# Performance work log

Hardware: AMD Instinct MI355X
Metric: run time of the kernel (lower is better)

## Reference

```python
"""Hybrid interleaved decoder trunk: sliding-window GQA with attention sinks (even layers) and
RWKV-7 time mixing (odd layers), each a gated Mamba-style widened branch, with Gemma-3n-style
per-layer input embeddings.

Inputs:
  x: (BATCH, SEQ, D_MODEL) residual stream
  p: (DEPTH, BATCH, SEQ, PLE_DIM) per-layer input embeddings
Output: (BATCH, SEQ, D_MODEL)
"""
import jax, jax.numpy as jnp
from jax import lax

D_MODEL = 1024
BATCH = 8
SEQ = 4096
DEPTH = 2

HEAD_DIM = 64
N_Q_HEADS = D_MODEL // HEAD_DIM
N_KV_HEADS = 4
GQA_GROUP = N_Q_HEADS // N_KV_HEADS
ATT_WIDTH = N_Q_HEADS * HEAD_DIM
KV_WIDTH = N_KV_HEADS * HEAD_DIM
ATT_IN = 2 * ATT_WIDTH + 2 * KV_WIDTH
WINDOW = 128
BLOCK = 128
ROPE_THETA = 10000.0
MASK_VALUE = -1e30

RWKV_HEAD = 64
RWKV_HEADS = D_MODEL // RWKV_HEAD
RWKV_WIDTH = RWKV_HEADS * RWKV_HEAD
DECAY_LORA = 64
AAA_LORA = 64
N_LERP = 6
GN_EPS = 64e-5

PLE_DIM = 256
NORM_EPS = 1e-6
N_ATTN_LAYERS = (DEPTH + 1) // 2
N_RWKV_LAYERS = DEPTH // 2


def rms_norm(x, g):
    xf = x.astype(jnp.float32)
    y = xf * lax.rsqrt(jnp.mean(xf * xf, axis=-1, keepdims=True) + NORM_EPS)
    return (y * g.astype(jnp.float32)).astype(x.dtype)


def rope(x, pos):
    half = HEAD_DIM // 2
    inv = ROPE_THETA ** (-jnp.arange(half, dtype=jnp.float32) / half)
    ang = pos.astype(jnp.float32)[:, None] * inv[None, :]
    cos = jnp.cos(ang)[None, :, None, :]
    sin = jnp.sin(ang)[None, :, None, :]
    xf = x.astype(jnp.float32)
    x1, x2 = xf[..., :half], xf[..., half:]
    out = jnp.concatenate([x1 * cos - x2 * sin, x2 * cos + x1 * sin], axis=-1)
    return out.astype(x.dtype)


def swa_sink_mixer(h, w_in, b_in, sinks, w_out):
    B, T, _ = h.shape
    nb = T // BLOCK
    proj = h @ w_in + b_in
    q, k, v, z = jnp.split(proj, [ATT_WIDTH, ATT_WIDTH + KV_WIDTH, ATT_WIDTH + 2 * KV_WIDTH], axis=-1)
    pos = jnp.arange(T)
    q = rope(q.reshape(B, T, N_Q_HEADS, HEAD_DIM), pos)
    k = rope(k.reshape(B, T, N_KV_HEADS, HEAD_DIM), pos)
    v = v.reshape(B, T, N_KV_HEADS, HEAD_DIM)
    qb = q.reshape(B, nb, BLOCK, N_KV_HEADS, GQA_GROUP, HEAD_DIM)
    kb = k.reshape(B, nb, BLOCK, N_KV_HEADS, HEAD_DIM)
    vb = v.reshape(B, nb, BLOCK, N_KV_HEADS, HEAD_DIM)
    pad = ((0, 0), (1, 0), (0, 0), (0, 0), (0, 0))
    kw = jnp.concatenate([jnp.pad(kb, pad)[:, :-1], kb], axis=2)
    vw = jnp.concatenate([jnp.pad(vb, pad)[:, :-1], vb], axis=2)
    s = jnp.einsum('bnqkgd,bnskd->bnkgqs', qb, kw).astype(jnp.float32) * (HEAD_DIM ** -0.5)
    qi = jnp.arange(BLOCK)[:, None] + BLOCK
    si = jnp.arange(2 * BLOCK)[None, :]
    diff = qi - si
    band = (diff >= 0) & (diff < WINDOW)
    has_prev = (jnp.arange(nb)[:, None] > 0) | (jnp.arange(2 * BLOCK)[None, :] >= BLOCK)
    mask = band[None, :, :] & has_prev[:, None, :]
    s = jnp.where(mask[None, :, None, None, :, :], s, MASK_VALUE)
    sink = jnp.broadcast_to(sinks.astype(jnp.float32).reshape(N_KV_HEADS, GQA_GROUP)[None, None, :, :, None, None],
                            s.shape[:-1] + (1,))
    probs = jax.nn.softmax(jnp.concatenate([s, sink], axis=-1), axis=-1)[..., :-1]
    o = jnp.einsum('bnkgqs,bnskd->bnqkgd', probs.astype(vw.dtype), vw).reshape(B, T, ATT_WIDTH)
    return (o * jax.nn.silu(z)) @ w_out


def rwkv7_mixer(h, mu, w_in, w0, w1, w2, a0, a1, a2, k_k, k_a, r_k, gn_g, gn_b, w_out):
    B, T, C = h.shape
    H, N = RWKV_HEADS, RWKV_HEAD
    xx = jnp.pad(h, ((0, 0), (1, 0), (0, 0)))[:, :-1] - h
    xs = h[None] + xx[None] * mu[:, None, None, :]
    proj = jnp.einsum('cbtd,dce->cbte', xs[:4], w_in.reshape(C, 4, RWKV_WIDTH))
    r, k, v, z = proj[0], proj[1], proj[2], proj[3]
    xw, xa = xs[4], xs[5]
    w = -jax.nn.softplus(-(w0 + jnp.tanh(xw @ w1) @ w2)) - 0.5
    decay = jnp.exp(-jnp.exp(w.astype(jnp.float32)))
    a = jax.nn.sigmoid(a0 + (xa @ a1) @ a2)
    r4 = r.reshape(B, T, H, N).astype(jnp.float32)
    k4 = k.reshape(B, T, H, N).astype(jnp.float32)
    v4 = v.reshape(B, T, H, N).astype(jnp.float32)
    a4 = a.reshape(B, T, H, N).astype(jnp.float32)
    d4 = decay.reshape(B, T, H, N)
    kk = k4 * k_k.reshape(H, N).astype(jnp.float32)
    kk = kk / jnp.maximum(jnp.sqrt(jnp.sum(kk * kk, axis=-1, keepdims=True)), 1e-12)
    k4 = k4 * (1.0 + (a4 - 1.0) * k_a.reshape(H, N).astype(jnp.float32))

    def step(S, inp):
        r_t, d_t, k_t, v_t, kk_t, a_t = inp
        sa = jnp.einsum('bhvk,bhk->bhv', S, -kk_t)
        S = S * d_t[:, :, None, :] + sa[..., None] * (kk_t * a_t)[:, :, None, :] + v_t[..., None] * k_t[:, :, None, :]
        y = jnp.einsum('bhvk,bhk->bhv', S, r_t)
        return S, y

    seq_in = tuple(jnp.swapaxes(t, 0, 1) for t in (r4, d4, k4, v4, kk, a4))
    S0 = jnp.zeros((B, H, N, N), jnp.float32)
    _, ys = lax.scan(step, S0, seq_in)
    y = jnp.swapaxes(ys, 0, 1)
    mean = jnp.mean(y, axis=-1, keepdims=True)
    var = jnp.mean(jnp.square(y - mean), axis=-1, keepdims=True)
    y = ((y - mean) * lax.rsqrt(var + GN_EPS)).reshape(B, T, C) * gn_g.astype(jnp.float32) + gn_b.astype(jnp.float32)
    bonus = jnp.sum(r4 * k4 * r_k.astype(jnp.float32), axis=-1, keepdims=True) * v4
    y = (y + bonus.reshape(B, T, C)).astype(h.dtype)
    return (y * jax.nn.silu(z)) @ w_out


def setup_inputs(seed: int = 0) -> dict:
    key = jax.random.key(seed)
    ks = jax.random.split(key, 32)
    f = jnp.float32
    nA, nR = N_ATTN_LAYERS, N_RWKV_LAYERS
    C = D_MODEL

    def nrm(k, shape, scale):
        return jax.random.normal(k, shape, f) * scale

    return {
        'x': jax.random.normal(ks[0], (BATCH, SEQ, C), f),
        'p': jax.random.normal(ks[1], (DEPTH, BATCH, SEQ, PLE_DIM), f),
        'norm_g': 1.0 + nrm(ks[2], (DEPTH, C), 0.02),
        'attn_w_in': nrm(ks[3], (nA, C, ATT_IN), C ** -0.5),
        'attn_b_in': nrm(ks[4], (nA, ATT_IN), 0.02),
        'attn_sinks': nrm(ks[5], (nA, N_Q_HEADS), 0.5),
        'attn_w_out': nrm(ks[6], (nA, ATT_WIDTH, C), ATT_WIDTH ** -0.5),
        'rwkv_mu': jax.random.uniform(ks[7], (nR, N_LERP, C), f),
        'rwkv_w_in': nrm(ks[8], (nR, C, 4 * RWKV_WIDTH), C ** -0.5),
        'rwkv_w0': -2.0 + nrm(ks[9], (nR, RWKV_WIDTH), 1.0),
        'rwkv_w1': nrm(ks[10], (nR, C, DECAY_LORA), C ** -0.5),
        'rwkv_w2': nrm(ks[11], (nR, DECAY_LORA, RWKV_WIDTH), 0.1 * DECAY_LORA ** -0.5),
        'rwkv_a0': nrm(ks[12], (nR, RWKV_WIDTH), 0.1),
        'rwkv_a1': nrm(ks[13], (nR, C, AAA_LORA), C ** -0.5),
        'rwkv_a2': nrm(ks[14], (nR, AAA_LORA, RWKV_WIDTH), AAA_LORA ** -0.5),
        'rwkv_k_k': 0.85 + nrm(ks[15], (nR, RWKV_WIDTH), 0.05),
        'rwkv_k_a': 1.0 + nrm(ks[16], (nR, RWKV_WIDTH), 0.05),
        'rwkv_r_k': nrm(ks[17], (nR, RWKV_HEADS, RWKV_HEAD), 0.1),
        'rwkv_gn_g': 1.0 + nrm(ks[18], (nR, RWKV_WIDTH), 0.02),
        'rwkv_gn_b': nrm(ks[19], (nR, RWKV_WIDTH), 0.02),
        'rwkv_w_out': nrm(ks[20], (nR, RWKV_WIDTH, C), RWKV_WIDTH ** -0.5),
        'ple_w_proj': nrm(ks[21], (DEPTH, PLE_DIM, C), PLE_DIM ** -0.5),
        'ple_w_gate': nrm(ks[22], (DEPTH, C, C), C ** -0.5),
        'final_norm_g': 1.0 + nrm(ks[23], (C,), 0.02),
    }


def reference(x, p, norm_g, attn_w_in, attn_b_in, attn_sinks, attn_w_out,
              rwkv_mu, rwkv_w_in, rwkv_w0, rwkv_w1, rwkv_w2, rwkv_a0, rwkv_a1, rwkv_a2,
              rwkv_k_k, rwkv_k_a, rwkv_r_k, rwkv_gn_g, rwkv_gn_b, rwkv_w_out,
              ple_w_proj, ple_w_gate, final_norm_g):
    h = x
    for i in range(DEPTH):
        hn = rms_norm(h, norm_g[i])
        j = i // 2
        if i % 2 == 0:
            m = swa_sink_mixer(hn, attn_w_in[j], attn_b_in[j], attn_sinks[j], attn_w_out[j])
        else:
            m = rwkv7_mixer(hn, rwkv_mu[j], rwkv_w_in[j], rwkv_w0[j], rwkv_w1[j], rwkv_w2[j],
                            rwkv_a0[j], rwkv_a1[j], rwkv_a2[j], rwkv_k_k[j], rwkv_k_a[j], rwkv_r_k[j],
                            rwkv_gn_g[j], rwkv_gn_b[j], rwkv_w_out[j])
        h = h + m
        h = h + jax.nn.sigmoid(h @ ple_w_gate[i]) * (p[i] @ ple_w_proj[i])
    return rms_norm(h, final_norm_g)
```

## Files before the change

### kernel.hip

```cpp
#include <hip/hip_runtime.h>
#include <hip/hip_cooperative_groups.h>
#include <cstdio>
#include <cstdint>
namespace cg = cooperative_groups;
namespace pg8 {
#define PG8_LAS __attribute__((address_space(3)))
typedef unsigned short bf16_t;
typedef short bf16x8 __attribute__((ext_vector_type(8)));
typedef float f32x4 __attribute__((ext_vector_type(4)));
typedef unsigned u32x4 __attribute__((ext_vector_type(4)));
constexpr int BM = 256, BK = 64, HALF = 128, HTB = HALF * BK * 2  , STAGE_BYTES = 8 * HTB, NXCD = 8, WGM = 8;

__host__ __device__ __forceinline__ int lds_byte(int r, int c) { const int st = (r >> 4) * 2 + (c >> 5), rr = r & 15, cc = c & 31, ob = rr * 64 + cc * 2; return st * 1024 + (ob ^ (((ob >> 9) & 1) << 5)); }
__host__ __device__ __forceinline__ void stage_rc(int b, int& R, int& C) { const int st = b / 1024, sb = b % 1024, swz = sb ^ (((sb >> 9) & 1) << 5); R = (st >> 1) * 16 + swz / 64; C = (st & 1) * 32 + (swz % 64) / 2; }
__host__ __device__ __forceinline__ int perm32(int rho) { const int n = rho >> 4, i = rho & 15; return 8 * (i >> 2) + 4 * n + (i & 3); }

struct Unit { int pm, pn; };
struct Gemm { const bf16_t* A; const bf16_t* Bt; int M, N, K; const bf16_t* A2 = nullptr; int nsplit = 1 << 30;
    __host__ __device__ __forceinline__ const bf16_t* asel(int pn) const { return pn < nsplit ? A : A2; } };

struct StaticOrder {
    int nM, nN, nwg, G, c;
    __host__ __device__ void init(int M, int N, int G_, int c_) { nM = M / BM; nN = N / BM; nwg = nM * nN; G = G_; c = c_; }
    __host__ __device__ bool next(int i, Unit& u) const {
// ... 495 lines not shown
        __syncthreads();
#pragma unroll
        for (int i = 0; i < 4; ++i) {
            const int c = tid + 512 * i, key = c >> 3, ch = c & 7;
            const u32x4 kv = pkv[i], vv = pvv[i];
            *(LAS u32x4*)(Kl + key * KP + ch * 16) = kv;
            LAS unsigned short* vp = (LAS unsigned short*)(Vt + (ch * 8) * VP + ((key ^ (ch << 2)) * 2));
            vp[0 * (VP / 2)] = (unsigned short)(vv.x & 0xffffu); vp[1 * (VP / 2)] = (unsigned short)(vv.x >> 16);
            vp[2 * (VP / 2)] = (unsigned short)(vv.y & 0xffffu); vp[3 * (VP / 2)] = (unsigned short)(vv.y >> 16);
            vp[4 * (VP / 2)] = (unsigned short)(vv.z & 0xffffu); vp[5 * (VP / 2)] = (unsigned short)(vv.z >> 16);
            vp[6 * (VP / 2)] = (unsigned short)(vv.w & 0xffffu); vp[7 * (VP / 2)] = (unsigned short)(vv.w >> 16);
        }
        if (unit + G < 1024) ATT_LOAD(unit + G);
        __syncthreads();
        const int g = wave >> 1, qh = wave & 1, h = kvh * 4 + g;
        const float sink2 = sinks[h] * 1.4426950408889634f;
        for (int mt = 0; mt < 4; ++mt) {
            const int qo0 = qh * 64 + mt * 16;
            const size_t row = (size_t)(b * T + n * 128 + qo0 + fr);
            const bf16_t* qp = QKVZ + row * ATT_IN + h * 64 + fq * 8;
            const bf16x8 q0 = *(const bf16x8*)qp, q1 = *(const bf16x8*)(qp + 32);
            const int kt0 = (qh * 4 + mt) < 6 ? (qh * 4 + mt) : 6;
            f32x4 s[10];
#pragma unroll
            for (int kt = 0; kt < 10; ++kt) {
                const LAS unsigned char* kp = Kl + ((kt0 + kt) * 16 + fr) * KP + fq * 16;
                const bf16x8 k0 = *(const LAS bf16x8*)kp, k1 = *(const LAS bf16x8*)(kp + 64);
                f32x4 acc = (f32x4){0.f, 0.f, 0.f, 0.f};
                acc = __builtin_amdgcn_mfma_f32_16x16x32_bf16(k0, q0, acc, 0, 0, 0);
                acc = __builtin_amdgcn_mfma_f32_16x16x32_bf16(k1, q1, acc, 0, 0, 0);
                s[kt] = acc;
            }
            const int qi = 128 + qo0 + fr;
            float mx = sink2;
#pragma unroll
            for (int kt = 0; kt < 10; ++kt)
#pragma unroll
                for (int r = 0; r < 4; ++r) { const int si = (kt0 + kt) * 16 + 4 * fq + r, df = qi - si; const bool ok = (df >= 0) && (df < 128) && (n > 0 || si >= 128);
                    const float v = ok ? s[kt][r] : -1e30f; s[kt][r] = v; mx = fmaxf(mx, v); }
            mx = fmaxf(mx, __shfl_xor(mx, 16)); mx = fmaxf(mx, __shfl_xor(mx, 32));
            float sum = 0.f;
#pragma unroll
            for (int kt = 0; kt < 10; ++kt)
#pragma unroll
                for (int r = 0; r < 4; ++r) { const float p = __builtin_amdgcn_exp2f(s[kt][r] - mx); s[kt][r] = p; sum += p; }
            sum += __shfl_xor(sum, 16); sum += __shfl_xor(sum, 32);
            sum += __builtin_amdgcn_exp2f(sink2 - mx);
            const float inv = 1.0f / sum;
            f32x4 o[4];
#pragma unroll
            for (int dt = 0; dt < 4; ++dt) o[dt] = (f32x4){0.f, 0.f, 0.f, 0.f};
#pragma unroll
            for (int kk = 0; kk < 5; ++kk) {
                const u32x4 pw = pack8(s[2 * kk], s[2 * kk + 1]);
                const bf16x8 pf = __builtin_bit_cast(bf16x8, pw);
#pragma unroll
                for (int dt = 0; dt < 4; ++dt) {
                    const int d = dt * 16 + fr, sw = ((d >> 3) & 7) << 2, keyA = 16 * (kt0 + 2 * kk) + 4 * fq, keyB = keyA + 16;
                    const u32x2 va = *(const LAS u32x2*)(Vt + d * VP + ((keyA ^ sw) * 2)), vb = *(const LAS u32x2*)(Vt + d * VP + ((keyB ^ sw) * 2));
                    const u32x4 vw = (u32x4){va.x, va.y, vb.x, vb.y};
                    o[dt] = __builtin_amdgcn_mfma_f32_16x16x32_bf16(__builtin_bit_cast(bf16x8, vw), pf, o[dt], 0, 0, 0);
                }
            }
            const bf16_t* zp = QKVZ + row * ATT_IN + 1536 + h * 64 + 4 * fq;
            bf16_t* op = OG + row * D + h * 64 + 4 * fq;
#pragma unroll
            for (int dt = 0; dt < 4; ++dt) {
                const u32x2 zw = *(const u32x2*)(zp + dt * 16);
                const float z0 = bflo(zw.x), z1 = bfhi(zw.x), z2 = bflo(zw.y), z3 = bfhi(zw.y);
                const float r0 = o[dt][0] * inv * z0 * fsigmoid(z0), r1 = o[dt][1] * inv * z1 * fsigmoid(z1), r2 = o[dt][2] * inv * z2 * fsigmoid(z2), r3 = o[dt][3] * inv * z3 * fsigmoid(z3);
                u32x2 w; w.x = cvt_pk_bf16(r0, r1); w.y = cvt_pk_bf16(r2, r3);
                *(u32x2*)(op + dt * 16) = w;
            }
        }
    }
}
template <int ROUND>
__device__ __forceinline__ void lerp_phase(const bf16_t* H1, const float* g1, const float* mu, bf16_t* HN, bf16_t* XS0, bf16_t* XS1, int G, int bid, int tid) {
    const int wave = __builtin_amdgcn_readfirstlane(tid >> 6), lane = tid & 63;
    const int gw = bid * NWAVES + wave, NGW = G * NWAVES;
    const float* mu0 = mu + (ROUND == 0 ? 0 : 2) * 1024; const float* mu1 = mu0 + 1024;
    f32x4 gq[4], m0q[4], m1q[4];
#pragma unroll
    for (int q = 0; q < 4; ++q) { const int col = (q >> 1) * 512 + lane * 8 + 4 * (q & 1); gq[q] = *(const f32x4*)(g1 + col); m0q[q] = *(const f32x4*)(mu0 + col); m1q[q] = *(const f32x4*)(mu1 + col); }
    u32x4 rc_[2], rp_[2];
#define LERP_LOAD(mm) do { const bool hp_ = ((mm) & (T - 1)) != 0; _Pragma("unroll") for (int j = 0; j < 2; ++j) { const size_t off_ = (size_t)(mm) * D + j * 512 + lane * 8; \
        rc_[j] = *(const u32x4*)(H1 + off_); rp_[j] = hp_ ? *(const u32x4*)(H1 + off_ - D) : (u32x4){0u, 0u, 0u, 0u}; } } while (0)
    if (gw < M) LERP_LOAD(gw);
    for (int m = gw; m < M; m += NGW) {
        f32x4 c[4], p[4];
        float sc = 0.f, sp = 0.f;
#pragma unroll
        for (int j = 0; j < 2; ++j) { unpack8(rc_[j], c[2 * j], c[2 * j + 1]); unpack8(rp_[j], p[2 * j], p[2 * j + 1]); }
        if (m + NGW < M) LERP_LOAD(m + NGW);
#pragma unroll
        for (int q = 0; q < 4; ++q) { sc += (c[q].x * c[q].x + c[q].y * c[q].y) + (c[q].z * c[q].z + c[q].w * c[q].w); sp += (p[q].x * p[q].x + p[q].y * p[q].y) + (p[q].z * p[q].z + p[q].w * p[q].w); }
        const float rc = 1.0f / sqrtf(wave_sum(sc) * (1.0f / D) + 1e-6f), rp = 1.0f / sqrtf(wave_sum(sp) * (1.0f / D) + 1e-6f);
#pragma unroll
        for (int j = 0; j < 2; ++j) {
            const int col = j * 512 + lane * 8; const size_t off = (size_t)m * D + col;
            f32x4 hn[2], xx[2], o0[2], o1[2];
#pragma unroll
            for (int e = 0; e < 2; ++e) {
                const f32x4 gv = gq[2 * j + e];
                hn[e] = c[2 * j + e] * rc * gv; xx[e] = p[2 * j + e] * rp * gv - hn[e];
                o0[e] = hn[e] + xx[e] * m0q[2 * j + e];
                o1[e] = hn[e] + xx[e] * m1q[2 * j + e];
            }
            if (ROUND == 0) *(u32x4*)(HN + off) = pack8(hn[0], hn[1]);
            *(u32x4*)(XS0 + off) = pack8(o0[0], o0[1]);
            *(u32x4*)(XS1 + off) = pack8(o1[0], o1[1]);
        }
    }
}
__device__ __forceinline__ void lora_mid_phase(const bf16_t* L, bf16_t* A2, int G, int bid, int tid) {
    const int gt = bid * NTHR + tid, NGT = G * NTHR;
    for (int i = gt; i < M * 16; i += NGT) {
        const int m = i >> 4, ch = i & 15, isA = ch >> 3, c8 = (ch & 7) * 8;
        const bool hasprev = (m & (T - 1)) != 0;
        f32x4 u0, u1, v0 = (f32x4){0.f, 0.f, 0.f, 0.f}, v1 = v0;
        unpack8(*(const u32x4*)(L + (size_t)m * 256 + isA * 128 + c8), u0, u1);
        if (hasprev) unpack8(*(const u32x4*)(L + (size_t)(m - 1) * 256 + isA * 128 + 64 + c8), v0, v1);
        u0 += v0; u1 += v1;
        if (!isA) {
#pragma unroll
            for (int e = 0; e < 4; ++e) { u0[e] = tanhf(u0[e]); u1[e] = tanhf(u1[e]); }
        }
        *(u32x4*)(A2 + (size_t)m * 128 + ch * 8) = pack8(u0, u1);
    }
}
#ifndef MK_SCAN_CHUNKED
#define MK_SCAN_CHUNKED 1
#endif
#if MK_SCAN_CHUNKED
typedef __bf16 ck_bf16x2_t __attribute__((ext_vector_type(2)));
__device__ __forceinline__ unsigned ck_cvt(float lo, float hi) { const f32x2 v = {lo, hi}; return __builtin_bit_cast(unsigned, __builtin_convertvector(v, ck_bf16x2_t)); }
constexpr int CK_RP = 144;
constexpr int CK_TP = 40;
constexpr int CK_ABAR = 0, CK_RBAR = 2304, CK_BTIL = 4608, CK_KTIL = 6912;
constexpr int CK_BT_T = 9216, CK_KT_T = 11776;
constexpr int CK_VT = 14336;
constexpr int CK_GAM = 15616;
constexpr int CK_BUF = 15872;
constexpr int CK_LD = 2 * CK_BUF;
constexpr int CK_PRIV = CK_LD + 2 * 4096;
constexpr int CK_PRIV_SZ = 2560;
__device__ __forceinline__ bf16x8 ck_ld2(const LAS unsigned char* p, int off2) {
    const u32x2 a = *(const LAS u32x2*)p, b = *(const LAS u32x2*)(p + off2); return __builtin_bit_cast(bf16x8, (u32x4){a.x, a.y, b.x, b.y}); }
__device__ __forceinline__ bf16x8 ck_ld1(const LAS unsigned char* p) {
    const u32x2 a = *(const LAS u32x2*)p; return __builtin_bit_cast(bf16x8, (u32x4){a.x, a.y, 0u, 0u}); }
__device__ __forceinline__ bf16x8 ck_pk4(const f32x4 x) { return __builtin_bit_cast(bf16x8, (u32x4){ck_cvt(x[0], x[1]), ck_cvt(x[2], x[3]), 0u, 0u}); }
#define CK_MFMA(a, b, c) __builtin_amdgcn_mfma_f32_16x16x32_bf16((a), (b), (c), 0, 0, 0)

__device__ __forceinline__ void scan_phase(LAS unsigned char* lds, const bf16_t* R, const bf16_t* Kb, const bf16_t* V, const bf16_t* WA, const float* k_k, const float* k_a, bf16_t* Y, int G, int bid, int tid) {
    const int wave = __builtin_amdgcn_readfirstlane(tid >> 6), lane = tid & 63, c = lane & 15, g = lane >> 4;
    const int pid = tid - 128, pt = (pid >> 4) & 15, pj = pid & 15;
    const bool producer = (wave >= 2) && (wave < 6), consumer = wave < 2;
    constexpr int NCH = T / 16;
    for (int unit = bid; unit < 256; unit += G) {
        const int b = unit >> 5, h = (unit >> 1) & 15, half = unit & 1;
        const size_t rowbase = (size_t)b * T;
        f32x4 kkw = (f32x4){0.f, 0.f, 0.f, 0.f}, kaw = kkw;
        if (producer) { kkw = *(const f32x4*)(k_k + h * 64 + 4 * pj); kaw = *(const f32x4*)(k_a + h * 64 + 4 * pj); }
        u32x2 rk = (u32x2){0u, 0u}, rr = rk, ra = rk, rl = rk; unsigned rv = 0u, vsave = 0u;
        f32x4 nkk = kkw, be = kkw, kp = kkw, rf = kkw, lf = kkw;
#define CK_LOAD(cn) do { const size_t m_ = rowbase + (size_t)(cn) * 16 + pt; \
            rk = *(const u32x2*)(Kb + m_ * D + h * 64 + 4 * pj); rr = *(const u32x2*)(R + m_ * D + h * 64 + 4 * pj); \
            rl = *(const u32x2*)(WA + m_ * 2048 + h * 64 + 4 * pj); ra = *(const u32x2*)(WA + m_ * 2048 + 1024 + h * 64 + 4 * pj); \
            rv = *(const unsigned*)(V + m_ * D + h * 64 + half * 32 + 2 * pj); } while (0)
#define CK_P1(cn) do { \
            const f32x4 kf_ = (f32x4){bflo(rk.x), bfhi(rk.x), bflo(rk.y), bfhi(rk.y)}, af_ = (f32x4){bflo(ra.x), bfhi(ra.x), bflo(ra.y), bfhi(ra.y)}; \
            lf = (f32x4){bflo(rl.x), bfhi(rl.x), bflo(rl.y), bfhi(rl.y)}; rf = (f32x4){bflo(rr.x), bfhi(rr.x), bflo(rr.y), bfhi(rr.y)}; \
            const f32x4 kv_ = kf_ * kkw; \
            float ss_ = (kv_.x * kv_.x + kv_.y * kv_.y) + (kv_.z * kv_.z + kv_.w * kv_.w); \
            ss_ = row16_sum(ss_); \
            const float invn_ = (ss_ > 1e-24f) ? __builtin_amdgcn_rsqf(ss_) : 1e12f;        \
            const f32x4 kk_ = kv_ * invn_; nkk = -kk_; be = kk_ * af_; \
            kp = kf_ * (1.0f + (af_ - 1.0f) * kaw); vsave = rv; \
            *(LAS f32x4*)(lds + CK_LD + ((cn) & 1) * 4096 + (pt * 64 + 4 * pj) * 4) = lf; } while (0)
        if (producer) { CK_LOAD(0); CK_P1(0); CK_LOAD(1); }
        f32x4 H[4];
#pragma unroll
        for (int kt = 0; kt < 4; ++kt) H[kt] = (f32x4){0.f, 0.f, 0.f, 0.f};
        __syncthreads();
        for (int it = 0; it <= NCH; ++it) {
            if (producer && it < NCH) {
                LAS unsigned char* buf = lds + (it & 1) * CK_BUF;
                const LAS unsigned char* ldp = lds + CK_LD + (it & 1) * 4096 + 16 * pj;
                f32x4 Gc = (f32x4){0.f, 0.f, 0.f, 0.f};
                const int w4 = 4 * (wave - 2);
#pragma unroll
                for (int s4 = 0; s4 < 16; s4 += 4) {
                    if (s4 <= w4) {
                        f32x4 x0 = *(const LAS f32x4*)(ldp + (s4 + 0) * 256), x1 = *(const LAS f32x4*)(ldp + (s4 + 1) * 256), x2 = *(const LAS f32x4*)(ldp + (s4 + 2) * 256), x3 = *(const LAS f32x4*)(ldp + (s4 + 3) * 256);
                        asm volatile("" : "+v"(x0), "+v"(x1), "+v"(x2), "+v"(x3));
                        if (s4 < w4) Gc += (x0 + x1) + (x2 + x3);
                        else { const f32x4 z4 = (f32x4){0.f, 0.f, 0.f, 0.f};
                            Gc += (s4 + 0 <= pt) ? x0 : z4; Gc += (s4 + 1 <= pt) ? x1 : z4; Gc += (s4 + 2 <= pt) ? x2 : z4; Gc += (s4 + 3 <= pt) ? x3 : z4; }
                    }
                }
                const f32x4 Gm = Gc - lf;
                f32x4 eA, eR, eN;
#pragma unroll
                for (int e = 0; e < 4; ++e) { eA[e] = __expf(Gm[e]); eR[e] = __expf(Gc[e]); eN[e] = __expf(-Gc[e]); }
                const f32x4 ab = nkk * eA, rb = rf * eR, bt = be * eN, kt_ = kp * eN;
                const unsigned ab0 = ck_cvt(ab.x, ab.y), ab1 = ck_cvt(ab.z, ab.w), rb0 = ck_cvt(rb.x, rb.y), rb1 = ck_cvt(rb.z, rb.w);
                const unsigned bt0 = ck_cvt(bt.x, bt.y), bt1 = ck_cvt(bt.z, bt.w), kt0 = ck_cvt(kt_.x, kt_.y), kt1 = ck_cvt(kt_.z, kt_.w);
                LAS unsigned char* rowp = buf + pt * CK_RP + pj * 8;
                *(LAS u32x2*)(rowp + CK_ABAR) = (u32x2){ab0, ab1}; *(LAS u32x2*)(rowp + CK_RBAR) = (u32x2){rb0, rb1};
                *(LAS u32x2*)(rowp + CK_BTIL) = (u32x2){bt0, bt1}; *(LAS u32x2*)(rowp + CK_KTIL) = (u32x2){kt0, kt1};
                LAS unsigned short* btT = (LAS unsigned short*)(buf + CK_BT_T + (4 * pj) * CK_TP + pt * 2);
                LAS unsigned short* ktT = (LAS unsigned short*)(buf + CK_KT_T + (4 * pj) * CK_TP + pt * 2);
                constexpr int TS = CK_TP / 2;
                btT[0] = (unsigned short)(bt0 & 0xffffu); btT[TS] = (unsigned short)(bt0 >> 16); btT[2 * TS] = (unsigned short)(bt1 & 0xffffu); btT[3 * TS] = (unsigned short)(bt1 >> 16);
                ktT[0] = (unsigned short)(kt0 & 0xffffu); ktT[TS] = (unsigned short)(kt0 >> 16); ktT[2 * TS] = (unsigned short)(kt1 & 0xffffu); ktT[3 * TS] = (unsigned short)(kt1 >> 16);
                LAS unsigned short* vT = (LAS unsigned short*)(buf + CK_VT + (2 * pj) * CK_TP + pt * 2);
                vT[0] = (unsigned short)(vsave & 0xffffu); vT[TS] = (unsigned short)(vsave >> 16);
                if (pt == 15) *(LAS f32x4*)(buf + CK_GAM + 16 * pj) = eR;
                if (it + 1 < NCH) { CK_P1(it + 1); if (it + 2 < NCH) CK_LOAD(it + 2); }
            }
            if (consumer && it > 0) {
                const int cn = it - 1;
                const LAS unsigned char* buf = lds + (cn & 1) * CK_BUF;
                LAS unsigned char* priv = lds + CK_PRIV + wave * CK_PRIV_SZ;
                LAS float* AabT = (LAS float*)priv; LAS float* Xch = (LAS float*)(priv + 1024); LAS unsigned char* UT = priv + 2048;
                f32x4 xab = (f32x4){0.f, 0.f, 0.f, 0.f}, xak = xab, xrb = xab, xrk = xab;
                bf16x8 pa[2], pr[2];
#pragma unroll
                for (int ks = 0; ks < 2; ++ks) {
                    const LAS unsigned char* rp = buf + c * CK_RP + (32 * ks + 4 * g) * 2;
                    pa[ks] = ck_ld2(rp + CK_ABAR, 32); pr[ks] = ck_ld2(rp + CK_RBAR, 32);
                    const bf16x8 pb = ck_ld2(rp + CK_BTIL, 32), pk = ck_ld2(rp + CK_KTIL, 32);
                    xab = CK_MFMA(pb, pa[ks], xab); xak = CK_MFMA(pk, pa[ks], xak); xrb = CK_MFMA(pb, pr[ks], xrb); xrk = CK_MFMA(pk, pr[ks], xrk);
                }
#pragma unroll
                for (int r = 0; r < 4; ++r) { const int s = 4 * g + r; if (!(s < c)) { xab[r] = 0.f; xak[r] = 0.f; } if (!(s <= c)) { xrb[r] = 0.f; xrk[r] = 0.f; } }
#pragma unroll
                for (int r = 0; r < 4; ++r) AabT[(4 * g + r) * 16 + c] = xab[r];
                const bf16x8 opak = ck_pk4(xak), oprb = ck_pk4(xrb), oprk = ck_pk4(xrk);
                bf16x8 oph[2];
#pragma unroll
                for (int ks = 0; ks < 2; ++ks) oph[ks] = __builtin_bit_cast(bf16x8, (u32x4){ck_cvt(H[2 * ks][0], H[2 * ks][1]), ck_cvt(H[2 * ks][2], H[2 * ks][3]), ck_cvt(H[2 * ks + 1][0], H[2 * ks + 1][1]), ck_cvt(H[2 * ks + 1][2], H[2 * ks + 1][3])});
                const bf16x8 opv = ck_ld1(buf + CK_VT + (wave * 16 + c) * CK_TP + g * 8);
                f32x4 rhs = (f32x4){0.f, 0.f, 0.f, 0.f};
                rhs = CK_MFMA(pa[0], oph[0], rhs); rhs = CK_MFMA(pa[1], oph[1], rhs); rhs = CK_MFMA(opak, opv, rhs);
                *(LAS f32x4*)(Xch + c * 16 + 4 * g) = rhs;
                asm volatile("s_waitcnt lgkmcnt(0)" ::: "memory");
                float u[16];
#pragma unroll
                for (int q = 0; q < 4; ++q) { const f32x4 x = *(const LAS f32x4*)(Xch + c * 16 + 4 * q); u[4 * q] = x[0]; u[4 * q + 1] = x[1]; u[4 * q + 2] = x[2]; u[4 * q + 3] = x[3]; }
                f32x4 cw[15][4];
#define CK_COLLD(ss) do { _Pragma("unroll") for (int q_ = ((ss) + 1) / 4; q_ < 4; ++q_) cw[(ss)][q_] = *(const LAS f32x4*)(AabT + (ss) * 16 + 4 * q_); } while (0)
                CK_COLLD(0); CK_COLLD(1);
#pragma unroll
                for (int s = 0; s < 15; ++s) {
                    if (s + 2 < 15) CK_COLLD(s + 2);
                    __builtin_amdgcn_sched_barrier(0);
#pragma unroll
                    for (int t = s + 1; t < 16; ++t) u[t] += cw[s][t >> 2][t & 3] * u[s];
                }
#undef CK_COLLD
                { u32x4 w0, w1; w0.x = ck_cvt(u[0], u[1]); w0.y = ck_cvt(u[2], u[3]); w0.z = ck_cvt(u[4], u[5]); w0.w = ck_cvt(u[6], u[7]);
                  w1.x = ck_cvt(u[8], u[9]); w1.y = ck_cvt(u[10], u[11]); w1.z = ck_cvt(u[12], u[13]); w1.w = ck_cvt(u[14], u[15]);
                  *(LAS u32x4*)(UT + c * 32) = w0; *(LAS u32x4*)(UT + c * 32 + 16) = w1; }
                asm volatile("s_waitcnt lgkmcnt(0)" ::: "memory");
                const bf16x8 opu = ck_ld1(UT + c * 32 + g * 8);
                f32x4 yy = (f32x4){0.f, 0.f, 0.f, 0.f};
                yy = CK_MFMA(pr[0], oph[0], yy); yy = CK_MFMA(pr[1], oph[1], yy); yy = CK_MFMA(oprb, opu, yy); yy = CK_MFMA(oprk, opv, yy);
                {
                    bf16_t* yp = Y + (rowbase + (size_t)cn * 16 + 4 * g) * D + h * 64 + half * 32 + wave * 16 + c;
#pragma unroll
                    for (int r = 0; r < 4; ++r) yp[(size_t)r * D] = (bf16_t)(ck_cvt(yy[r], 0.f) & 0xffffu);
                }
#pragma unroll
                for (int kt = 0; kt < 4; ++kt) {
                    const bf16x8 opb = ck_ld1(buf + CK_BT_T + (16 * kt + c) * CK_TP + g * 8), opk = ck_ld1(buf + CK_KT_T + (16 * kt + c) * CK_TP + g * 8);
                    f32x4 hh = H[kt];
                    hh = CK_MFMA(opb, opu, hh); hh = CK_MFMA(opk, opv, hh);
                    H[kt] = hh * *(const LAS f32x4*)(buf + CK_GAM + (16 * kt + 4 * g) * 4);
                }
            }
            __syncthreads();
        }
    }
#undef CK_LOAD
#undef CK_P1
}
#else
constexpr int TC = 32;
constexpr int SC_VEC = TC * 5 * 64 * 4;
constexpr int SC_VP = 36;
constexpr int SC_V = 32 * SC_VP * 4;
constexpr int SC_Y = TC * 32 * 4;
constexpr int SC_BUF = SC_VEC + SC_V + SC_Y;
__device__ __forceinline__ void scan_phase(LAS unsigned char* lds, const bf16_t* R, const bf16_t* Kb, const bf16_t* V, const bf16_t* WA, const float* k_k, const float* k_a, bf16_t* Y, int G, int bid, int tid) {
    const int wave = __builtin_amdgcn_readfirstlane(tid >> 6), lane = tid & 63, rg = lane >> 4, cc = lane & 15;
    const int pt = tid >> 4, pj = tid & 15;
    for (int unit = bid; unit < 256; unit += G) {
        const int b = unit >> 5, h = (unit >> 1) & 15, half = unit & 1;
        const size_t rowbase = (size_t)b * T;
        const f32x4 kkw = *(const f32x4*)(k_k + h * 64 + 4 * pj), kaw = *(const f32x4*)(k_a + h * 64 + 4 * pj);
        f32x2 S01 = (f32x2){0.f, 0.f}, S23 = (f32x2){0.f, 0.f};
        u32x2 rk, rr, ra, rl; unsigned rv;
#define SCAN_LOAD(cn) do { const size_t m_ = rowbase + (size_t)(cn) * TC + pt; \
            rk = *(const u32x2*)(Kb + m_ * D + h * 64 + 4 * pj); rr = *(const u32x2*)(R + m_ * D + h * 64 + 4 * pj); \
            rl = *(const u32x2*)(WA + m_ * 2048 + h * 64 + 4 * pj); ra = *(const u32x2*)(WA + m_ * 2048 + 1024 + h * 64 + 4 * pj); \
            rv = *(const unsigned*)(V + m_ * D + h * 64 + half * 32 + 2 * pj); } while (0)
        SCAN_LOAD(0);
        __syncthreads();
        for (int cn = 0; cn < T / TC; ++cn) {
            LAS unsigned char* buf = lds + (cn & 1) * SC_BUF;
            {
                const f32x4 kf = (f32x4){bflo(rk.x), bfhi(rk.x), bflo(rk.y), bfhi(rk.y)}, af = (f32x4){bflo(ra.x), bfhi(ra.x), bflo(ra.y), bfhi(ra.y)};
                const f32x4 lf = (f32x4){bflo(rl.x), bfhi(rl.x), bflo(rl.y), bfhi(rl.y)}, rf = (f32x4){bflo(rr.x), bfhi(rr.x), bflo(rr.y), bfhi(rr.y)};
                const f32x4 kv = kf * kkw;
                float ss = (kv.x * kv.x + kv.y * kv.y) + (kv.z * kv.z + kv.w * kv.w);
                ss = row16_sum(ss);
                const float invn = 1.0f / fmaxf(sqrtf(ss), 1e-12f);
                const f32x4 kk = kv * invn;
                const f32x4 kp = kf * (1.0f + (af - 1.0f) * kaw);
                f32x4 dd; dd.x = __expf(lf.x); dd.y = __expf(lf.y); dd.z = __expf(lf.z); dd.w = __expf(lf.w);
                LAS f32x4* vp = (LAS f32x4*)(buf + pt * 1280) + pj;
                vp[0] = -kk; vp[16] = dd; vp[32] = kk * af; vp[48] = kp; vp[64] = rf;
                LAS float* vv = (LAS float*)(buf + SC_VEC) + (2 * pj) * SC_VP + pt;
                vv[0] = bflo(rv); vv[SC_VP] = bfhi(rv);
            }
            if (cn + 1 < T / TC) SCAN_LOAD(cn + 1);
            __syncthreads();
            if (cn > 0) {
                const LAS float* yb = (const LAS float*)(lds + ((cn - 1) & 1) * SC_BUF + SC_VEC + SC_V + pt * 128) + 2 * pj;
                const size_t m_ = rowbase + (size_t)(cn - 1) * TC + pt;
                *(unsigned*)(Y + m_ * D + h * 64 + half * 32 + 2 * pj) = cvt_pk_bf16(yb[0], yb[1]);
            }
            const int rloc = wave * 4 + rg;
            LAS float* yrow = (LAS float*)(buf + SC_VEC + SC_V) + rloc;
            const unsigned va0 = (unsigned)(size_t)(buf + cc * 16), ra0 = (unsigned)(size_t)(buf + SC_VEC + rloc * SC_VP * 4);
#define SC_LD5(NK, DD, BE, KP, RF, AR, OFF) do { \
                asm volatile("ds_read_b128 %0, %1 offset:%2" : "=&v"(NK) : "v"(AR), "i"((OFF))); asm volatile("ds_read_b128 %0, %1 offset:%2" : "=&v"(DD) : "v"(AR), "i"((OFF) + 256)); \
                asm volatile("ds_read_b128 %0, %1 offset:%2" : "=&v"(BE) : "v"(AR), "i"((OFF) + 512)); asm volatile("ds_read_b128 %0, %1 offset:%2" : "=&v"(KP) : "v"(AR), "i"((OFF) + 768)); \
                asm volatile("ds_read_b128 %0, %1 offset:%2" : "=&v"(RF) : "v"(AR), "i"((OFF) + 1024)); } while (0)
            f32x4 nk, dd, be, kp, rf, nk1, dd1, be1, kp1, rf1, nk2, dd2, be2, kp2, rf2, vcur, vnxt;
            SC_LD5(nk, dd, be, kp, rf, va0, 0); SC_LD5(nk1, dd1, be1, kp1, rf1, va0, 1280);
            asm volatile("ds_read_b128 %0, %1" : "=&v"(vcur) : "v"(ra0));
            asm volatile("s_waitcnt lgkmcnt(0)" : "+v"(nk), "+v"(dd), "+v"(be), "+v"(kp), "+v"(rf), "+v"(nk1), "+v"(dd1), "+v"(be1), "+v"(kp1), "+v"(rf1), "+v"(vcur));
            vnxt = vcur;
            float sa;
            { f32x2 pa = S01 * (f32x2){nk.x, nk.y}; pa = S23 * (f32x2){nk.z, nk.w} + pa; sa = row16_sum(pa.x + pa.y); }
            float ykeep = 0.f;
#define SC_STEP(J, VSEL, LDV, VOFF, WAITN) do { \
                SC_LD5(nk2, dd2, be2, kp2, rf2, va8, ((J) + 2) * 1280); \
                if (LDV) asm volatile("ds_read_b128 %0, %1 offset:%2" : "=&v"(vnxt) : "v"(ra8), "i"((VOFF))); \
                asm volatile("s_waitcnt lgkmcnt(" #WAITN ")" : "+v"(nk1), "+v"(dd1), "+v"(be1), "+v"(kp1), "+v"(rf1)); \
                const float vv_ = (VSEL); \
                S01 = S01 * (f32x2){dd.x, dd.y} + (f32x2){be.x, be.y} * sa + (f32x2){kp.x, kp.y} * vv_; \
                S23 = S23 * (f32x2){dd.z, dd.w} + (f32x2){be.z, be.w} * sa + (f32x2){kp.z, kp.w} * vv_; \
                f32x2 pa_ = S01 * (f32x2){nk1.x, nk1.y}; pa_ = S23 * (f32x2){nk1.z, nk1.w} + pa_; \
                f32x2 py_ = S01 * (f32x2){rf.x, rf.y}; py_ = S23 * (f32x2){rf.z, rf.w} + py_; \
                float y_ = py_.x + py_.y, a2_ = pa_.x + pa_.y; \
                y_ = DPP_XADD(y_, 0xB1); a2_ = DPP_XADD(a2_, 0xB1); y_ = DPP_XADD(y_, 0x4E); a2_ = DPP_XADD(a2_, 0x4E); \
                y_ = DPP_XADD(y_, 0x141); a2_ = DPP_XADD(a2_, 0x141); y_ = DPP_XADD(y_, 0x140); a2_ = DPP_XADD(a2_, 0x140); \
                sa = a2_; \
                ykeep = __builtin_bit_cast(float, __builtin_amdgcn_update_dpp(__builtin_bit_cast(int, y_), __builtin_bit_cast(int, ykeep), 0x111, 0xF, 0xF, false));   \
                nk = nk1; dd = dd1; be = be1; kp = kp1; rf = rf1; nk1 = nk2; dd1 = dd2; be1 = be2; kp1 = kp2; rf1 = rf2; } while (0)
#pragma unroll 1
            for (int t8 = 0; t8 < TC; t8 += 8) {
                const unsigned va8 = va0 + (unsigned)t8 * 1280u, ra8 = ra0 + (unsigned)t8 * 4u;
                SC_STEP(0, vcur.x, 0, 0, 5); SC_STEP(1, vcur.y, 0, 0, 5); SC_STEP(2, vcur.z, 1, 16, 6); SC_STEP(3, vcur.w, 0, 0, 5);
                asm volatile("" : "+v"(vnxt)); vcur = vnxt;
                SC_STEP(4, vcur.x, 0, 0, 5); SC_STEP(5, vcur.y, 0, 0, 5); SC_STEP(6, vcur.z, 1, 32, 6); SC_STEP(7, vcur.w, 0, 0, 5);
                asm volatile("" : "+v"(vnxt)); vcur = vnxt;
                if (t8 & 8) yrow[(t8 + 7 - cc) * 32] = ykeep;
            }
// ... 221 lines not shown
```

Before: 1.797 ms.

## Offload RWKV scan operand loads and prep to a dedicated producer wave group

Adds a third wave role (waves 6+) that performs the global loads and per-chunk preprocessing (key normalisation, decay/bonus terms) for the RWKV chunked scan. It stages the results in a new double-buffered LDS region, and the existing producer waves read them back instead of computing them. The aim is to take global-memory latency and preprocessing off the critical path of the producer waves that build the intra-chunk matrices. In exchange it uses more LDS and adds LDS round-trips, and it depends on the block launching enough waves (at least 8) with correct barrier ordering across the three roles.

```diff
diff --git a/kernel.hip b/kernel.hip
--- a/kernel.hip
+++ b/kernel.hip
@@ -671,41 +671,50 @@
 __device__ __forceinline__ bf16x8 ck_pk4(const f32x4 x) { return __builtin_bit_cast(bf16x8, (u32x4){ck_cvt(x[0], x[1]), ck_cvt(x[2], x[3]), 0u, 0u}); }
 #define CK_MFMA(a, b, c) __builtin_amdgcn_mfma_f32_16x16x32_bf16((a), (b), (c), 0, 0, 0)
 
+constexpr int CK_STG = CK_PRIV + 2 * CK_PRIV_SZ;
+constexpr int CK_STG_SZ = 4 * 4096 + 1024;
 __device__ __forceinline__ void scan_phase(LAS unsigned char* lds, const bf16_t* R, const bf16_t* Kb, const bf16_t* V, const bf16_t* WA, const float* k_k, const float* k_a, bf16_t* Y, int G, int bid, int tid) {
     const int wave = __builtin_amdgcn_readfirstlane(tid >> 6), lane = tid & 63, c = lane & 15, g = lane >> 4;
     const int pid = tid - 128, pt = (pid >> 4) & 15, pj = pid & 15;
-    const bool producer = (wave >= 2) && (wave < 6), consumer = wave < 2;
+    const int pid1 = tid - 384, pta = (pid1 >> 4) & 7, ptb = pta + 8;
+    const bool producer = (wave >= 2) && (wave < 6), producer1 = wave >= 6, consumer = wave < 2;
     constexpr int NCH = T / 16;
     for (int unit = bid; unit < 256; unit += G) {
         const int b = unit >> 5, h = (unit >> 1) & 15, half = unit & 1;
         const size_t rowbase = (size_t)b * T;
         f32x4 kkw = (f32x4){0.f, 0.f, 0.f, 0.f}, kaw = kkw;
-        if (producer) { kkw = *(const f32x4*)(k_k + h * 64 + 4 * pj); kaw = *(const f32x4*)(k_a + h * 64 + 4 * pj); }
-        u32x2 rk = (u32x2){0u, 0u}, rr = rk, ra = rk, rl = rk; unsigned rv = 0u, vsave = 0u;
-        f32x4 nkk = kkw, be = kkw, kp = kkw, rf = kkw, lf = kkw;
-#define CK_LOAD(cn) do { const size_t m_ = rowbase + (size_t)(cn) * 16 + pt; \
-            rk = *(const u32x2*)(Kb + m_ * D + h * 64 + 4 * pj); rr = *(const u32x2*)(R + m_ * D + h * 64 + 4 * pj); \
-            rl = *(const u32x2*)(WA + m_ * 2048 + h * 64 + 4 * pj); ra = *(const u32x2*)(WA + m_ * 2048 + 1024 + h * 64 + 4 * pj); \
-            rv = *(const unsigned*)(V + m_ * D + h * 64 + half * 32 + 2 * pj); } while (0)
-#define CK_P1(cn) do { \
-            const f32x4 kf_ = (f32x4){bflo(rk.x), bfhi(rk.x), bflo(rk.y), bfhi(rk.y)}, af_ = (f32x4){bflo(ra.x), bfhi(ra.x), bflo(ra.y), bfhi(ra.y)}; \
-            lf = (f32x4){bflo(rl.x), bfhi(rl.x), bflo(rl.y), bfhi(rl.y)}; rf = (f32x4){bflo(rr.x), bfhi(rr.x), bflo(rr.y), bfhi(rr.y)}; \
+        if (producer1) { kkw = *(const f32x4*)(k_k + h * 64 + 4 * pj); kaw = *(const f32x4*)(k_a + h * 64 + 4 * pj); }
+        u32x2 rkA = (u32x2){0u, 0u}, rrA = rkA, raA = rkA, rlA = rkA, rkB = rkA, rrB = rkA, raB = rkA, rlB = rkA; unsigned rvA = 0u, rvB = 0u;
+#define CK_LOAD(X, ptx, cn) do { const size_t m_ = rowbase + (size_t)(cn) * 16 + (ptx); \
+            rk##X = *(const u32x2*)(Kb + m_ * D + h * 64 + 4 * pj); rr##X = *(const u32x2*)(R + m_ * D + h * 64 + 4 * pj); \
+            rl##X = *(const u32x2*)(WA + m_ * 2048 + h * 64 + 4 * pj); ra##X = *(const u32x2*)(WA + m_ * 2048 + 1024 + h * 64 + 4 * pj); \
+            rv##X = *(const unsigned*)(V + m_ * D + h * 64 + half * 32 + 2 * pj); } while (0)
+#define CK_P1(X, ptx, cn) do { \
+            const f32x4 kf_ = (f32x4){bflo(rk##X.x), bfhi(rk##X.x), bflo(rk##X.y), bfhi(rk##X.y)}, af_ = (f32x4){bflo(ra##X.x), bfhi(ra##X.x), bflo(ra##X.y), bfhi(ra##X.y)}; \
+            const f32x4 lf_ = (f32x4){bflo(rl##X.x), bfhi(rl##X.x), bflo(rl##X.y), bfhi(rl##X.y)}, rf_ = (f32x4){bflo(rr##X.x), bfhi(rr##X.x), bflo(rr##X.y), bfhi(rr##X.y)}; \
             const f32x4 kv_ = kf_ * kkw; \
             float ss_ = (kv_.x * kv_.x + kv_.y * kv_.y) + (kv_.z * kv_.z + kv_.w * kv_.w); \
             ss_ = row16_sum(ss_); \
             const float invn_ = (ss_ > 1e-24f) ? __builtin_amdgcn_rsqf(ss_) : 1e12f;        \
-            const f32x4 kk_ = kv_ * invn_; nkk = -kk_; be = kk_ * af_; \
-            kp = kf_ * (1.0f + (af_ - 1.0f) * kaw); vsave = rv; \
-            *(LAS f32x4*)(lds + CK_LD + ((cn) & 1) * 4096 + (pt * 64 + 4 * pj) * 4) = lf; } while (0)
-        if (producer) { CK_LOAD(0); CK_P1(0); CK_LOAD(1); }
+            const f32x4 kk_ = kv_ * invn_; \
+            LAS unsigned char* st_ = lds + CK_STG + ((cn) & 1) * CK_STG_SZ + ((ptx) * 64 + 4 * pj) * 4; \
+            *(LAS f32x4*)(st_) = -kk_; *(LAS f32x4*)(st_ + 4096) = kk_ * af_; *(LAS f32x4*)(st_ + 8192) = kf_ * (1.0f + (af_ - 1.0f) * kaw); *(LAS f32x4*)(st_ + 12288) = rf_; \
+            *(LAS unsigned*)(lds + CK_STG + ((cn) & 1) * CK_STG_SZ + 16384 + ((ptx) * 16 + pj) * 4) = rv##X; \
+            *(LAS f32x4*)(lds + CK_LD + ((cn) & 1) * 4096 + ((ptx) * 64 + 4 * pj) * 4) = lf_; } while (0)
+        if (producer1) { CK_LOAD(A, pta, 0); CK_LOAD(B, ptb, 0); CK_P1(A, pta, 0); CK_P1(B, ptb, 0); CK_LOAD(A, pta, 1); CK_LOAD(B, ptb, 1); }
         f32x4 H[4];
 #pragma unroll
         for (int kt = 0; kt < 4; ++kt) H[kt] = (f32x4){0.f, 0.f, 0.f, 0.f};
         __syncthreads();
         for (int it = 0; it <= NCH; ++it) {
+            if (producer1 && it + 1 < NCH) { CK_P1(A, pta, it + 1); CK_P1(B, ptb, it + 1); if (it + 2 < NCH) { CK_LOAD(A, pta, it + 2); CK_LOAD(B, ptb, it + 2); } }
             if (producer && it < NCH) {
                 LAS unsigned char* buf = lds + (it & 1) * CK_BUF;
                 const LAS unsigned char* ldp = lds + CK_LD + (it & 1) * 4096 + 16 * pj;
+                const LAS unsigned char* stp = lds + CK_STG + (it & 1) * CK_STG_SZ + (pt * 64 + 4 * pj) * 4;
+                f32x4 nkk = *(const LAS f32x4*)(stp), be = *(const LAS f32x4*)(stp + 4096), kp = *(const LAS f32x4*)(stp + 8192), rf = *(const LAS f32x4*)(stp + 12288), lf = *(const LAS f32x4*)(ldp + pt * 256);
+                unsigned vsave = *(const LAS unsigned*)(lds + CK_STG + (it & 1) * CK_STG_SZ + 16384 + (pt * 16 + pj) * 4);
+                asm volatile("" : "+v"(nkk), "+v"(be), "+v"(kp), "+v"(rf), "+v"(lf), "+v"(vsave));
                 f32x4 Gc = (f32x4){0.f, 0.f, 0.f, 0.f};
                 const int w4 = 4 * (wave - 2);
 #pragma unroll
@@ -736,7 +745,6 @@
                 LAS unsigned short* vT = (LAS unsigned short*)(buf + CK_VT + (2 * pj) * CK_TP + pt * 2);
                 vT[0] = (unsigned short)(vsave & 0xffffu); vT[TS] = (unsigned short)(vsave >> 16);
                 if (pt == 15) *(LAS f32x4*)(buf + CK_GAM + 16 * pj) = eR;
-                if (it + 1 < NCH) { CK_P1(it + 1); if (it + 2 < NCH) CK_LOAD(it + 2); }
             }
             if (consumer && it > 0) {
                 const int cn = it - 1;
```

Measured after the change: 1.776 ms. About the same (-1.2%).
